# Optimization experiments

Measured on AMD Instinct MI355X. Metric: run time of the kernel, lower is better.

## Reference

```python
import jax
import jax.numpy as jnp
from jax import lax

D_MODEL = 1024
BATCH = 2
SEQ = 16384
DEPTH = 4

CTX_LEN = 256
GRID_W = 64
HEAD_DIM = 64
GROUP_HEADS = 4
GROUP_W = GROUP_HEADS * HEAD_DIM
N_MIXERS = 4
MIX_W = N_MIXERS * GROUP_W
MLA_Q_RANK = 256
MLA_KV_RANK = 128
MLA_NOPE = 64
MLA_ROPE = 32
MLA_V = 64
MLA_BLOCK = 128
RET_CHUNK = 128
NA_KR = 8
NA_KC = 16
SWA_KV_HEADS = 2
SWA_WINDOW = 128
SWA_BLOCK = 128
FFN_HIDDEN = ((8 * D_MODEL + 3 * 256 - 1) // (3 * 256)) * 256
ROPE_THETA = 10000.0
EPS = 1e-6
NEG_INF = -1e30

IN_SIZES = (MLA_Q_RANK, MLA_KV_RANK, MLA_ROPE,
            GROUP_W, GROUP_W, GROUP_W, GROUP_W, GROUP_W,
            GROUP_W, GROUP_W, GROUP_W,
            GROUP_W, SWA_KV_HEADS * HEAD_DIM, SWA_KV_HEADS * HEAD_DIM)
IN_W = sum(IN_SIZES)
IN_SPLIT = tuple(sum(IN_SIZES[:i + 1]) for i in range(len(IN_SIZES) - 1))


def rms_norm(x, g):
    xf = x.astype(jnp.float32)
    y = xf * lax.rsqrt(jnp.mean(xf * xf, axis=-1, keepdims=True) + EPS)
    return (y * g.astype(jnp.float32)).astype(x.dtype)


def head_rms(t):
    return t * lax.rsqrt(jnp.mean(t * t, axis=-1, keepdims=True) + EPS)


def heads(t, h):
    b, n, _ = t.shape
    return t.reshape(b, n, h, -1).transpose(0, 2, 1, 3)


def merge_heads(t):
    b, h, n, d = t.shape
    return t.transpose(0, 2, 1, 3).reshape(b, n, h * d)


def rope_1d(x, pos):
    d = x.shape[-1]
    inv = ROPE_THETA ** (-jnp.arange(0, d, 2, dtype=jnp.float32) / d)
    ang = pos.astype(jnp.float32)[:, None] * inv[None, :]
    cos, sin = jnp.cos(ang), jnp.sin(ang)
    xf = x.astype(jnp.float32)
    x1, x2 = xf[..., : d // 2], xf[..., d // 2:]
    return jnp.concatenate([x1 * cos - x2 * sin, x2 * cos + x1 * sin], axis=-1).astype(x.dtype)


def rope_2d(x, row, col):
    h = x.shape[-1] // 2
    return jnp.concatenate([rope_1d(x[..., :h], row), rope_1d(x[..., h:], col)], axis=-1)


def softmax_attend(q, k, v, scale, sink=None):
    s = jnp.einsum('bhqd,bhkd->bhqk', q, k, preferred_element_type=jnp.float32) * scale
    if sink is not None:
        s = jnp.concatenate([s, jnp.broadcast_to(sink.astype(jnp.float32)[None, :, None, None], s.shape[:-1] + (1,))], axis=-1)
    p = jax.nn.softmax(s, axis=-1)
    if sink is not None:
        p = p[..., :-1]
    return jnp.einsum('bhqk,bhkd->bhqd', p.astype(v.dtype), v)


def mla_mixer(xcq, xckv, xkr, ycq, yckv, ykr, row, col, q_norm, w_uq, kv_norm, w_ukv):
    H = GROUP_HEADS
    scale = (MLA_NOPE + MLA_ROPE) ** -0.5

    def qkv(cq, ckv, kr, rotate):
        q = heads(rms_norm(cq, q_norm) @ w_uq, H)
        kv = heads(rms_norm(ckv, kv_norm) @ w_ukv, H)
        q_nope, q_rope = q[..., :MLA_NOPE], q[..., MLA_NOPE:]
        k_nope, v = kv[..., :MLA_NOPE], kv[..., MLA_NOPE:]
        k_rope = kr[:, None]
        if rotate:
            q_rope = rope_2d(q_rope, row, col)
            k_rope = rope_2d(k_rope, row, col)
        k_rope = jnp.broadcast_to(k_rope, k_nope.shape[:-1] + (MLA_ROPE,))
        return (jnp.concatenate([q_nope, q_rope], axis=-1),
                jnp.concatenate([k_nope, k_rope], axis=-1), v)

    qx, kx, vx = qkv(xcq, xckv, xkr, True)
    qy, ky, vy = qkv(ycq, yckv, ykr, False)
    k_all = jnp.concatenate([kx, ky], axis=2)
    v_all = jnp.concatenate([vx, vy], axis=2)
    B, _, S, dq = qx.shape
    nb = S // MLA_BLOCK
    qb = jnp.moveaxis(qx.reshape(B, H, nb, MLA_BLOCK, dq), 2, 0)
    ob = lax.map(lambda qblk: softmax_attend(qblk, k_all, v_all, scale), qb)
    ox = jnp.moveaxis(ob, 0, 2).reshape(B, H, S, MLA_V)
    oy = softmax_attend(qy, ky, vy, scale)
    return merge_heads(ox), merge_heads(oy)


def retention_scan(q, k, v, log_g, state0):
    B, H, T, _ = q.shape
    C = RET_CHUNK
    n = T // C
    i = jnp.arange(C, dtype=jnp.float32)
    diff = i[:, None] - i[None, :]
    lg = log_g[:, None, None]
    inner_decay = jnp.where(diff >= 0, jnp.exp(lg * jnp.maximum(diff, 0.0)), 0.0)
    q_decay = jnp.exp(lg * (i + 1.0)[:, None])
    k_decay = jnp.exp(lg * (C - 1.0 - i)[:, None])
    chunk_decay = jnp.exp(lg * C)

    def chunks(t):
        return jnp.moveaxis(t.reshape(B, H, n, C, t.shape[-1]), 2, 0)

    def step(state, inp):
        qc, kc, vc = inp
        att = jnp.einsum('bhid,bhjd->bhij', qc, kc) * inner_decay
        out = (jnp.einsum('bhij,bhjd->bhid', att, vc)
               + jnp.einsum('bhid,bhde->bhie', qc, state) * q_decay)
        state = state * chunk_decay + jnp.einsum('bhjd,bhje->bhde', kc * k_decay, vc)
        return state, out

    state, out = lax.scan(step, state0, (chunks(q), chunks(k), chunks(v)))
    return jnp.moveaxis(out, 0, 2).reshape(B, H, T, v.shape[-1]), state


def retention_mixer(xq, xk, xv, xgf, xgb, yq, yk, yv, ygf, ygb, decay, row, col):
    H = GROUP_HEADS
    f32 = jnp.float32
    kscale = HEAD_DIM ** -0.5
    q = rope_2d(heads(xq, H), row, col).astype(f32)
    k = rope_2d(heads(xk, H), row, col).astype(f32) * kscale
    v = heads(xv, H).astype(f32)
    qy = heads(yq, H).astype(f32)
    ky = heads(yk, H).astype(f32) * kscale
    vy = heads(yv, H).astype(f32)
    log_g = jax.nn.log_sigmoid(decay.astype(f32))
    zero = jnp.zeros((q.shape[0], H, HEAD_DIM, HEAD_DIM), f32)
    flip = lambda t: jnp.flip(t, axis=2)
    yf, sf = retention_scan(qy, ky, vy, log_g[0], zero)
    of, _ = retention_scan(q, k, v, log_g[0], sf)
    yb, sb = retention_scan(flip(qy), flip(ky), flip(vy), log_g[1], zero)
    ob, _ = retention_scan(flip(q), flip(k), flip(v), log_g[1], sb)

    def gate_merge(o_f, o_b, gf, gb):
        out = (head_rms(o_f) * jax.nn.silu(heads(gf, H).astype(f32))
               + head_rms(flip(o_b)) * jax.nn.silu(heads(gb, H).astype(f32)))
        return merge_heads(out).astype(gf.dtype)

    return gate_merge(of, ob, xgf, xgb), gate_merge(yf, yb, ygf, ygb)


def na_mixer(xq, xk, xv, yq, yk, yv, rpb):
    B, S, _ = xq.shape
    H, d = GROUP_HEADS, HEAD_DIM
    rows = S // GRID_W
    kr = min(NA_KR, rows)
    scale = d ** -0.5
    q = xq.reshape(B, rows, GRID_W, H, d)
    k = xk.reshape(B, rows, GRID_W, H, d)
    v = xv.reshape(B, rows, GRID_W, H, d)
    r = jnp.arange(rows)
    r0 = jnp.clip(r - kr // 2, 0, rows - kr)
    row_idx = r0[:, None] + jnp.arange(kr)[None, :]
    kg = k[:, row_idx]
    vg = v[:, row_idx]
    c = jnp.arange(GRID_W)
    c0 = jnp.clip(c - NA_KC // 2, 0, GRID_W - NA_KC)
    col_in = (c[None, :] >= c0[:, None]) & (c[None, :] < c0[:, None] + NA_KC)
    dr = row_idx - r[:, None] + NA_KR - 1
    dc = jnp.clip(c[None, :] - c[:, None], -(NA_KC - 1), NA_KC - 1) + NA_KC - 1
    bias = rpb[:, dr[:, None, :, None], dc[None, :, None, :]].astype(jnp.float32)
    s_loc = jnp.einsum('brchd,brkwhd->bhrckw', q, kg, preferred_element_type=jnp.float32) * scale + bias
    s_loc = jnp.where(col_in[:, None, :], s_loc, NEG_INF)
    kyh = yk.reshape(B, -1, H, d)
    vyh = yv.reshape(B, -1, H, d)
    s_ctx = jnp.einsum('brchd,blhd->bhrcl', q, kyh, preferred_element_type=jnp.float32) * scale
    n_loc = kr * GRID_W
    p = jax.nn.softmax(jnp.concatenate([s_loc.reshape(B, H, rows, GRID_W, n_loc), s_ctx], axis=-1), axis=-1)
    p_loc = p[..., :n_loc].reshape(B, H, rows, GRID_W, kr, GRID_W).astype(xv.dtype)
    p_ctx = p[..., n_loc:].astype(xv.dtype)
    ox = (jnp.einsum('bhrckw,brkwhd->brchd', p_loc, vg)
          + jnp.einsum('bhrcl,blhd->brchd', p_ctx, vyh)).reshape(B, S, H * d)
    oy = softmax_attend(heads(yq, H), heads(yk, H), heads(yv, H), scale)
    return ox, merge_heads(oy)


def swa_mixer(xq, xk, xv, yq, yk, yv, sink, row, col):
    B, S, _ = xq.shape
    Hq, Hk = GROUP_HEADS, SWA_KV_HEADS
    G = Hq // Hk
    d = HEAD_DIM
    Bl = SWA_BLOCK
    nb = S // Bl
    scale = d ** -0.5
    q = rope_2d(heads(xq, Hq), row, col)
    k = rope_2d(heads(xk, Hk), row, col)
    v = heads(xv, Hk)
    qb = q.reshape(B, Hk, G, nb, Bl, d)

    def window(t):
        tp = jnp.pad(t, ((0, 0), (0, 0), (Bl, Bl), (0, 0))).reshape(B, Hk, nb + 2, Bl, d)
        return jnp.concatenate([tp[:, :, :-2], tp[:, :, 1:-1], tp[:, :, 2:]], axis=3)

    kw, vw = window(k), window(v)
    qi = jnp.arange(Bl)
    j = jnp.arange(3 * Bl)
    blk = jnp.arange(nb)
    key_pos = (blk[:, None] - 1) * Bl + j[None, :]
    delta = j[None, :] - Bl - qi[:, None]
    valid = (jnp.abs(delta) <= SWA_WINDOW)[None] & ((key_pos >= 0) & (key_pos < S))[:, None, :]
    s_win = jnp.einsum('bkgnqd,bknjd->bkgnqj', qb, kw, preferred_element_type=jnp.float32) * scale
    s_win = jnp.where(valid, s_win, NEG_INF)
    ky = heads(yk, Hk)
    vy = heads(yv, Hk)
    L = ky.shape[2]
    s_ctx = jnp.einsum('bkgnqd,bkld->bkgnql', qb, ky, preferred_element_type=jnp.float32) * scale
    s_sink = jnp.broadcast_to(sink.astype(jnp.float32).reshape(Hk, G, 1, 1, 1), (B, Hk, G, nb, Bl, 1))
    p = jax.nn.softmax(jnp.concatenate([s_win, s_ctx, s_sink], axis=-1), axis=-1)
    ox = (jnp.einsum('bkgnqj,bknjd->bkgnqd', p[..., :3 * Bl].astype(xv.dtype), vw)
          + jnp.einsum('bkgnql,bkld->bkgnqd', p[..., 3 * Bl:3 * Bl + L].astype(xv.dtype), vy))
    ox = ox.reshape(B, Hq, S, d)
    oy = softmax_attend(heads(yq, Hq), jnp.repeat(ky, G, axis=1), jnp.repeat(vy, G, axis=1), scale, sink)
    return merge_heads(ox), merge_heads(oy)


def token_mixers(px, py, row, col, mla_q_norm, mla_w_uq, mla_kv_norm, mla_w_ukv, ret_decay, na_rpb, swa_sink):
    xs = jnp.split(px, IN_SPLIT, axis=-1)
    ys = jnp.split(py, IN_SPLIT, axis=-1)
    mla_x, mla_y = mla_mixer(xs[0], xs[1], xs[2], ys[0], ys[1], ys[2], row, col,
                             mla_q_norm, mla_w_uq, mla_kv_norm, mla_w_ukv)
    ret_x, ret_y = retention_mixer(xs[3], xs[4], xs[5], xs[6], xs[7],
                                   ys[3], ys[4], ys[5], ys[6], ys[7], ret_decay, row, col)
    na_x, na_y = na_mixer(xs[8], xs[9], xs[10], ys[8], ys[9], ys[10], na_rpb)
    swa_x, swa_y = swa_mixer(xs[11], xs[12], xs[13], ys[11], ys[12], ys[13], swa_sink, row, col)
    return (jnp.concatenate([mla_x, ret_x, na_x, swa_x], axis=-1),
            jnp.concatenate([mla_y, ret_y, na_y, swa_y], axis=-1))


def swiglu(h, w1, w3, w2):
    return (jax.nn.silu(h @ w1) * (h @ w3)) @ w2

# ... rest of the reference not shown
```

## Files before the change

kernel.hip:

```cpp
#include <hip/hip_runtime.h>
#include <hip/hip_cooperative_groups.h>
#include <cstdio>
#include <cstdint>
namespace cg = cooperative_groups;

#ifndef MULTI_LAUNCH
#define MULTI_LAUNCH 0
#endif

typedef unsigned short bf16_t;
typedef short bf16x8 __attribute__((ext_vector_type(8)));
typedef short s16x4 __attribute__((ext_vector_type(4)));
typedef float f32x4 __attribute__((ext_vector_type(4)));
typedef float f32x2 __attribute__((ext_vector_type(2)));
typedef __bf16 bf2_t __attribute__((ext_vector_type(2)));
typedef unsigned u32x4 __attribute__((ext_vector_type(4)));
typedef unsigned u32x2 __attribute__((ext_vector_type(2)));
#define MK4(a,b,c,d) ((u32x4){(a),(b),(c),(d)})
#define MK2(a,b) ((u32x2){(a),(b)})

#define NROWS 33280
#define NLAT 32768
#define PW 3072
#define LOG2E 1.4426950408889634f
// ... 129 lines not shown
    int col = cb * 64 + (tid & 63), kp = tid >> 6;
    const float* w = p.ada_w + (size_t)l * 1024 * 6144 + (size_t)(kp * 256) * 6144 + col;
    float a0 = 0.f, a1 = 0.f, a2 = 0.f;
#pragma unroll 8
    for (int k = 0; k < 256; ++k) {
      float wv = w[(size_t)k * 6144];
      a0 += s[kp * 256 + k] * wv; a1 += s[1024 + kp * 256 + k] * wv; a2 += s[2048 + kp * 256 + k] * wv;
    }
    red[(kp * 3 + 0) * 64 + (tid & 63)] = a0; red[(kp * 3 + 1) * 64 + (tid & 63)] = a1; red[(kp * 3 + 2) * 64 + (tid & 63)] = a2;
    __syncthreads();
    if (tid < 192) {
      int v = tid >> 6, cc = tid & 63;
      float sum = red[(0 * 3 + v) * 64 + cc] + red[(1 * 3 + v) * 64 + cc] + red[(2 * 3 + v) * 64 + cc] + red[(3 * 3 + v) * 64 + cc];
      p.mod[(size_t)(l * 3 + v) * 6144 + cb * 64 + cc] = sum + p.ada_b[l * 6144 + cb * 64 + cc];
    }
  }
  if (bid == (nb > 1 ? 1 : 0)) {
    int pos = tid;
    for (int i = 0; i < 16; ++i) {
      float inv = exp2f(-(float)(2 * i) / 32.f * 13.287712379549449f);
      float ang = (float)pos * inv;
      float n = rintf(ang * 0.15915494309189535f);
      float r = fmaf(-n, 6.28318548202514648f, ang); r = fmaf(-n, -1.74845553146951715e-07f, r);
      p.rope64[(pos * 16 + i) * 2] = cosf(r); p.rope64[(pos * 16 + i) * 2 + 1] = sinf(r);
    }
    for (int i = 0; i < 8; ++i) {
      float inv = exp2f(-(float)(2 * i) / 16.f * 13.287712379549449f);
      float ang = (float)pos * inv;
      float n = rintf(ang * 0.15915494309189535f);
      float r = fmaf(-n, 6.28318548202514648f, ang); r = fmaf(-n, -1.74845553146951715e-07f, r);
      p.rope32[(pos * 8 + i) * 2] = cosf(r); p.rope32[(pos * 8 + i) * 2 + 1] = sinf(r);
    }
  }
}

__device__ void norm_phase(const Params& p, int l, int which, int bid, int nb) {
  const int wave = otid() >> 6, lane = otid() & 63;
  const float* g = (which == 0 ? p.norm1_g : p.norm2_g) + l * 1024;
  for (int row = bid * 4 + wave; row < NROWS; row += nb * 4) {
    const float* src = which == 0 ? xsrc(p, l, row) : xrow(p, row);
    const float* md = p.mod + (size_t)(l * 3 + modv(row)) * 6144 + which * 3072;
    f32x4 v[4], g4[4], sh[4], sc[4]; float ss = 0.f;
#pragma unroll
    for (int i = 0; i < 4; ++i) {
      int col = i * 256 + lane * 4;
      v[i] = *(const f32x4*)(src + col); g4[i] = *(const f32x4*)(g + col); sh[i] = *(const f32x4*)(md + col); sc[i] = *(const f32x4*)(md + 1024 + col);
    }
#pragma unroll
    for (int i = 0; i < 4; ++i) ss += v[i][0] * v[i][0] + v[i][1] * v[i][1] + v[i][2] * v[i][2] + v[i][3] * v[i][3];
    ss = wave_sum(ss);
    float rinv = rsqrtf(ss * (1.f / 1024.f) + 1e-6f);
#pragma unroll
    for (int i = 0; i < 4; ++i) {
      int col = i * 256 + lane * 4;
      f32x4 y;
#pragma unroll
      for (int j = 0; j < 4; ++j) y[j] = (v[i][j] * rinv * g4[i][j]) * (1.f + sc[i][j]) + sh[i][j];
      *(u32x2*)(p.ACT + (size_t)row * 1024 + col) = MK2(pack2(y[0], y[1]), pack2(y[2], y[3]));
    }
  }
}

__device__ void final_norm_phase(const Params& p, int bid, int nb) {
  const int wave = otid() >> 6, lane = otid() & 63;
  for (int row = bid * 4 + wave; row < NLAT; row += nb * 4) {
    float* src = p.out + (size_t)row * 1024;
    f32x4 v[4]; float ss = 0.f;
#pragma unroll
    for (int i = 0; i < 4; ++i) { v[i] = *(const f32x4*)(src + i * 256 + lane * 4); ss += v[i][0] * v[i][0] + v[i][1] * v[i][1] + v[i][2] * v[i][2] + v[i][3] * v[i][3]; }
    ss = wave_sum(ss);
    float rinv = rsqrtf(ss * (1.f / 1024.f) + 1e-6f);
#pragma unroll
    for (int i = 0; i < 4; ++i) {
      int col = i * 256 + lane * 4;
      f32x4 g4 = *(const f32x4*)(p.final_g + col);
      f32x4 y;
#pragma unroll
      for (int j = 0; j < 4; ++j) y[j] = v[i][j] * rinv * g4[j];
      *(f32x4*)(src + col) = y;
    }
  }
}

#define GSTR 64
template <class Epi>
__device__ __forceinline__ void gemm_tile(const bf16_t* __restrict__ A, int lda, const bf16_t* __restrict__ Bt, int ldb, int K, int m0, int n0,
                                          const Epi& epi, char* lds) {
  bf16_t* As = (bf16_t*)lds;
  bf16_t* Bs = As + 2 * 128 * GSTR;
  const int tid = otid(), wave = tid >> 6, lane = tid & 63, wm = wave >> 1, wn = wave & 1, lr = lane & 15, quad = lane >> 4;
  const int lrow = tid >> 3, lch = tid & 7, wch = lch ^ (lrow & 7);
  rsrc_t gar = mkbuf(A + (size_t)m0 * lda), gbr = mkbuf(Bt + (size_t)n0 * ldb);
  unsigned aoff[4], boff[4];
#pragma unroll
  for (int i = 0; i < 4; ++i) { aoff[i] = (unsigned)((lrow + 32 * i) * lda + lch * 8) * 2u; boff[i] = (unsigned)((lrow + 32 * i) * ldb + lch * 8) * 2u; }
  u32x4 ra0[4], rb0[4], ra1[4], rb1[4];
  f32x4 acc[4][4];
#pragma unroll
  for (int i = 0; i < 4; ++i)
#pragma unroll
    for (int j = 0; j < 4; ++j) acc[i][j] = (f32x4){0.f, 0.f, 0.f, 0.f};
  const int nk = K >> 6;
#pragma unroll
  for (int i = 0; i < 4; ++i) { ra0[i] = bload16(gar, aoff[i], 0); rb0[i] = bload16(gbr, boff[i], 0); }
#pragma unroll
  for (int i = 0; i < 4; ++i) { ra1[i] = bload16(gar, aoff[i], 128u); rb1[i] = bload16(gbr, boff[i], 128u); }
  __syncthreads();
#pragma unroll
  for (int i = 0; i < 4; ++i) { *(u32x4*)(As + (lrow + 32 * i) * GSTR + wch * 8) = ra0[i]; *(u32x4*)(Bs + (lrow + 32 * i) * GSTR + wch * 8) = rb0[i]; }
  __syncthreads();
  const int rsw = (quad ^ (lr & 7)) * 8;
  const bf16_t* as0 = As + (wm * 64 + lr) * GSTR;
  const bf16_t* bs0 = Bs + (wn * 64 + lr) * GSTR;
#define GEMM_COMPUTE(BUF)                                                                                         \
  {                                                                                                               \
    const bf16_t* as = as0 + (BUF) * 128 * GSTR;                                                                  \
    const bf16_t* bs = bs0 + (BUF) * 128 * GSTR;                                                                  \
    _Pragma("unroll") for (int ks = 0; ks < 2; ++ks) {                                                            \
      bf16x8 af[4], bfr[4];                                                                                       \
      _Pragma("unroll") for (int i = 0; i < 4; ++i) {                                                             \
        af[i] = *(const bf16x8*)(as + i * 16 * GSTR + (rsw ^ (ks * 32)));                                         \
        bfr[i] = *(const bf16x8*)(bs + i * 16 * GSTR + (rsw ^ (ks * 32)));                                        \
      }                                                                                                           \
      _Pragma("unroll") for (int mi = 0; mi < 4; ++mi)                                                            \
        _Pragma("unroll") for (int ni = 0; ni < 4; ++ni) acc[mi][ni] = mfma16(bfr[ni], af[mi], acc[mi][ni]);      \
    }                                                                                                             \
  }
  for (int kt = 0; kt < nk; kt += 2) {
    if (kt + 2 < nk) {
      const unsigned so = (unsigned)(kt + 2) * 128u;
#pragma unroll
      for (int i = 0; i < 4; ++i) { ra0[i] = bload16(gar, aoff[i], so); rb0[i] = bload16(gbr, boff[i], so); }
    }
    GEMM_COMPUTE(0)
#pragma unroll
    for (int i = 0; i < 4; ++i) { *(u32x4*)(As + 128 * GSTR + (lrow + 32 * i) * GSTR + wch * 8) = ra1[i]; *(u32x4*)(Bs + 128 * GSTR + (lrow + 32 * i) * GSTR + wch * 8) = rb1[i]; }
    __syncthreads();
    if (kt + 3 < nk) {
      const unsigned so = (unsigned)(kt + 3) * 128u;
#pragma unroll
      for (int i = 0; i < 4; ++i) { ra1[i] = bload16(gar, aoff[i], so); rb1[i] = bload16(gbr, boff[i], so); }
    }
    GEMM_COMPUTE(1)
    if (kt + 2 < nk) {
#pragma unroll
      for (int i = 0; i < 4; ++i) { *(u32x4*)(As + (lrow + 32 * i) * GSTR + wch * 8) = ra0[i]; *(u32x4*)(Bs + (lrow + 32 * i) * GSTR + wch * 8) = rb0[i]; }
    }
    __syncthreads();
  }
#undef GEMM_COMPUTE
  epi(acc, m0 + wm * 64, n0 + wn * 64, lr, quad);
}

__device__ __forceinline__ void tile_coord(int t, int nN, int& pm, int& pn) {
  const int nM = 260, GM = 8;
  int gsz = GM * nN; int g = t / gsz, r = t % gsz; int fm = g * GM; int gm = min(GM, nM - fm);
  pm = fm + (r % gm); pn = r / gm;
}
__device__ __forceinline__ int xcd_tile(int round, int bid, int nb) { return round * nb + (bid & 7) * (nb >> 3) + (bid >> 3); }

struct EpiWin {
  bf16_t* P;
  __device__ __forceinline__ void operator()(f32x4 (&acc)[4][4], int mb, int nbs, int lr, int quad) const {
#pragma unroll
    for (int mi = 0; mi < 4; ++mi) {
      bf16_t* rp = P + (size_t)(mb + mi * 16 + lr) * PW + nbs + quad * 4;
#pragma unroll
      for (int ni = 0; ni < 4; ++ni) *(u32x2*)(rp + ni * 16) = MK2(pack2(acc[mi][ni][0], acc[mi][ni][1]), pack2(acc[mi][ni][2], acc[mi][ni][3]));
    }
  }
};

struct EpiResid {
  const Params* p; int l; int goff; int use_src;
  __device__ __forceinline__ void operator()(f32x4 (&acc)[4][4], int mb, int nbs, int lr, int quad) const {
#pragma unroll
    for (int mi = 0; mi < 4; ++mi) {
      int row = mb + mi * 16 + lr;
      const float* gate = p->mod + (size_t)(l * 3 + modv(row)) * 6144 + goff;
      const float* src = use_src ? xsrc(*p, l, row) : xrow(*p, row);
      float* dst = xrow(*p, row);
#pragma unroll
      for (int ni = 0; ni < 4; ++ni) {
        int col = nbs + ni * 16 + quad * 4;
        f32x4 g4 = *(const f32x4*)(gate + col), x4 = *(const f32x4*)(src + col);
#pragma unroll
        for (int j = 0; j < 4; ++j) x4[j] += g4[j] * acc[mi][ni][j];
        *(f32x4*)(dst + col) = x4;
      }
    }
  }
};

struct EpiFfn1 {
  bf16_t* U;
  __device__ __forceinline__ void operator()(f32x4 (&acc)[4][4], int mb, int nbs, int lr, int quad) const {
#pragma unroll
    for (int mi = 0; mi < 4; ++mi) {
      int row = mb + mi * 16 + lr;
#pragma unroll
      for (int pr = 0; pr < 2; ++pr) {
        int ucol = ((nbs + pr * 32) >> 5) * 16 + quad * 4;
        float u[4];
#pragma unroll
        for (int j = 0; j < 4; ++j) u[j] = silu_f(acc[mi][2 * pr][j]) * acc[mi][2 * pr + 1][j];
        *(u32x2*)(U + (size_t)row * 2816 + ucol) = MK2(pack2(u[0], u[1]), pack2(u[2], u[3]));
      }
    }
  }
};

struct EpiUq {
  const Params* p;
  __device__ __forceinline__ void operator()(f32x4 (&acc)[4][4], int mb, int nbs, int lr, int quad) const {
#pragma unroll
    for (int mi = 0; mi < 4; ++mi) {
      int row = mb + mi * 16 + lr;
      const bf16_t* cq = p->P + (size_t)row * PW + C_CQ + quad * 64;
      float ss = 0.f;
#pragma unroll
      for (int i = 0; i < 8; ++i) {
        u32x4 w = *(const u32x4*)(cq + i * 8);
        float a;
        a = lo_f(w.x); ss += a * a; a = hi_f(w.x); ss += a * a; a = lo_f(w.y); ss += a * a; a = hi_f(w.y); ss += a * a;
        a = lo_f(w.z); ss += a * a; a = hi_f(w.z); ss += a * a; a = lo_f(w.w); ss += a * a; a = hi_f(w.w); ss += a * a;
      }
      ss += __shfl_xor(ss, 16); ss += __shfl_xor(ss, 32);
      float rinv = rsqrtf(ss * (1.f / 256.f) + 1e-6f);
      bool latent = row < NLAT;
      int tok = row & 16383, prow = tok >> 6, pcol = tok & 63;
#pragma unroll
      for (int ni = 0; ni < 4; ++ni) {
        int col = nbs + ni * 16 + quad * 4;
        int sub = ((nbs >> 4) + ni) % 6;
        float v[4];
#pragma unroll
        for (int j = 0; j < 4; ++j) v[j] = acc[mi][ni][j] * rinv;
        if (sub >= 4) {
          float o[4];
#pragma unroll
          for (int j = 0; j < 4; ++j) o[j] = __shfl_xor(v[j], 32);
          if (latent) {
            int pos = sub == 4 ? prow : pcol;
#pragma unroll
            for (int j = 0; j < 4; ++j) {
              int i = (quad & 1) * 4 + j;
              float cs = p->rope32[(pos * 8 + i) * 2], sn = p->rope32[(pos * 8 + i) * 2 + 1];
              v[j] = quad < 2 ? v[j] * cs - o[j] * sn : v[j] * cs + o[j] * sn;
            }
          }
        }
        *(u32x2*)(p->Qm + (size_t)row * 384 + col) = MK2(pack2(v[0], v[1]), pack2(v[2], v[3]));
      }
    }
  }
};

__device__ __forceinline__ void mla_key_of_row(int row, int& b, int& key) {
  if (row < NLAT) { b = row >> 14; key = row & 16383; } else { b = (row - NLAT) >> 8; key = 16384 + ((row - NLAT) & 255); }
}

struct EpiUkv {
  const Params* p;
  __device__ __forceinline__ void operator()(f32x4 (&acc)[4][4], int mb, int nbs, int lr, int quad) const {
    int h = nbs >> 7, isv = (nbs >> 6) & 1;
#pragma unroll
    for (int mi = 0; mi < 4; ++mi) {
      int row = mb + mi * 16 + lr;
      const bf16_t* ck = p->P + (size_t)row * PW + C_CKV + quad * 32;
      float ss = 0.f;
#pragma unroll
      for (int i = 0; i < 4; ++i) {
        u32x4 w = *(const u32x4*)(ck + i * 8);
        float a;
        a = lo_f(w.x); ss += a * a; a = hi_f(w.x); ss += a * a; a = lo_f(w.y); ss += a * a; a = hi_f(w.y); ss += a * a;
        a = lo_f(w.z); ss += a * a; a = hi_f(w.z); ss += a * a; a = lo_f(w.w); ss += a * a; a = hi_f(w.w); ss += a * a;
      }
      ss += __shfl_xor(ss, 16); ss += __shfl_xor(ss, 32);
      float rinv = rsqrtf(ss * (1.f / 128.f) + 1e-6f);
      int b, key; mla_key_of_row(row, b, key);
      size_t kidx = (size_t)(b * 4 + h) * 16640 + key;
      bf16_t* dst = isv ? p->Vm + kidx * 64 : p->Km + kidx * 96;
#pragma unroll
      for (int ni = 0; ni < 4; ++ni) {
        f32x4 a = acc[mi][ni];
        *(u32x2*)(dst + ni * 16 + quad * 4) = MK2(pack2(a[0] * rinv, a[1] * rinv), pack2(a[2] * rinv, a[3] * rinv));
      }
    }
  }
};

__device__ __forceinline__ void rope64_pair_vals(const bf16_t* base, int pr, int prow, int pcol, const float* rope64, bool rotate, float (&o1)[8], float (&o2)[8], int& c0) {
  c0 = pr < 2 ? pr : pr + 2;
  int pos = pr < 2 ? prow : pcol, i0 = (pr & 1) * 8;
  u32x4 a = *(const u32x4*)(base + c0 * 8), b = *(const u32x4*)(base + (c0 + 2) * 8);
  unsigned aw[4] = {a.x, a.y, a.z, a.w}, bw[4] = {b.x, b.y, b.z, b.w};
#pragma unroll
  for (int e = 0; e < 8; ++e) {
    float x1 = (e & 1) ? hi_f(aw[e >> 1]) : lo_f(aw[e >> 1]);
    float x2 = (e & 1) ? hi_f(bw[e >> 1]) : lo_f(bw[e >> 1]);
    if (rotate) {
      float cs = rope64[(pos * 16 + i0 + e) * 2], sn = rope64[(pos * 16 + i0 + e) * 2 + 1];
      o1[e] = x1 * cs - x2 * sn; o2[e] = x2 * cs + x1 * sn;
    } else { o1[e] = x1; o2[e] = x2; }
  }
}
__device__ __forceinline__ u32x4 pack8(const float (&o)[8]) { return MK4(pack2(o[0], o[1]), pack2(o[2], o[3]), pack2(o[4], o[5]), pack2(o[6], o[7])); }

#define VSTR 80
__device__ void ret_prep_item(const Params& p, int l, int c, int h, char* lds) {
  bf16_t* vL = (bf16_t*)lds;
  bf16_t* kfL = vL + 128 * VSTR;
  bf16_t* kbL = kfL + 128 * VSTR;
  const int tid = otid(), wave = tid >> 6, lane = tid & 63, lr = lane & 15, quad = lane >> 4;
  const bool latent = c < 256;
  const int r0 = c * 128;
  float df = p.ret_decay[l * 8 + h], db = p.ret_decay[l * 8 + 4 + h];
  float lgf = -log1pf(__expf(-df)) * LOG2E, lgb = -log1pf(__expf(-db)) * LOG2E;
  __syncthreads();
#pragma unroll
  for (int i = 0; i < 2; ++i) {
    int idx = tid + 256 * i, r = idx >> 2, pr = idx & 3;
    int row = r0 + r, tok = row & 16383, prow = tok >> 6, pcol = tok & 63;
    bf16_t* kb = p.P + (size_t)row * PW + C_RK + h * 64;
    float o1[8], o2[8]; int c0;
    rope64_pair_vals(kb, pr, prow, pcol, p.rope64, latent, o1, o2, c0);
    if (latent) { *(u32x4*)(kb + c0 * 8) = pack8(o1); *(u32x4*)(kb + (c0 + 2) * 8) = pack8(o2); }
    float wf = exp2f(lgf * (float)(127 - r)) * 0.125f, wb = exp2f(lgb * (float)r) * 0.125f;
    float t1[8], t2[8];
#pragma unroll
    for (int e = 0; e < 8; ++e) { t1[e] = o1[e] * wf; t2[e] = o2[e] * wf; }
    *(u32x4*)(kfL + r * VSTR + c0 * 8) = pack8(t1); *(u32x4*)(kfL + r * VSTR + (c0 + 2) * 8) = pack8(t2);
#pragma unroll
    for (int e = 0; e < 8; ++e) { t1[e] = o1[e] * wb; t2[e] = o2[e] * wb; }
    *(u32x4*)(kbL + r * VSTR + c0 * 8) = pack8(t1); *(u32x4*)(kbL + r * VSTR + (c0 + 2) * 8) = pack8(t2);
    if (latent) {
      bf16_t* qb = p.P + (size_t)row * PW + C_RQ + h * 64;
      rope64_pair_vals(qb, pr, prow, pcol, p.rope64, true, o1, o2, c0);
      *(u32x4*)(qb + c0 * 8) = pack8(o1); *(u32x4*)(qb + (c0 + 2) * 8) = pack8(o2);
    }
  }
#pragma unroll
  for (int i = 0; i < 4; ++i) {
    int idx = tid + 256 * i, r = idx >> 3, ch = idx & 7;
    *(u32x4*)(vL + r * VSTR + ch * 8) = *(const u32x4*)(p.P + (size_t)(r0 + r) * PW + C_RV + h * 64 + ch * 8);
  }
  __syncthreads();
  f32x4 acc[2][4];
#pragma unroll
  for (int d = 0; d < 2; ++d)
#pragma unroll
// ... 349 lines not shown
  __device__ __forceinline__ float operator()(int t, int qi, int kj, float s) const {
    int j = t * 64 + kj; int df = dir == 0 ? qi - j : j - qi;
    return df >= 0 ? s * 0.125f * __builtin_amdgcn_exp2f(lg * (float)df) : 0.f; } };

__device__ void ret_out_item(const Params& p, int l, int c, int h, char* lds) {
  const int lane = otid() & 63, wave = otid() >> 6, lr = lane & 15, quad = lane >> 4;
  int r0 = c * 128;
  bf16x8 qf[2][2];
  load_q<2>(qf, p.P + (size_t)r0 * PW + C_RQ + h * 64, PW);
  f32x4 res[4][2];
#pragma unroll
  for (int dt = 0; dt < 4; ++dt) { res[dt][0] = (f32x4){0.f, 0.f, 0.f, 0.f}; res[dt][1] = (f32x4){0.f, 0.f, 0.f, 0.f}; }
  TileContig tf{p.P + (size_t)r0 * PW + C_RK + h * 64, p.P + (size_t)r0 * PW + C_RV + h * 64, (size_t)64 * PW, (size_t)64 * PW};
#pragma unroll 1
  for (int dir = 0; dir < 2; ++dir) {
    float d = p.ret_decay[l * 8 + dir * 4 + h];
    float lg = -log1pf(__expf(-d)) * LOG2E;
    f32x4 o[4][2]; float m[2] = {0.f, 0.f}, ls[2] = {0.f, 0.f};
#pragma unroll
    for (int dt = 0; dt < 4; ++dt) { o[dt][0] = (f32x4){0.f, 0.f, 0.f, 0.f}; o[dt][1] = (f32x4){0.f, 0.f, 0.f, 0.f}; }
    rsrc_t str = mkbuf(p.St + ((size_t)(dir * 260 + c) * 4 + h) * 4096);
#pragma unroll
    for (int ks = 0; ks < 2; ++ks)
#pragma unroll
      for (int et = 0; et < 4; ++et) {
        bf16x8 af = __builtin_bit_cast(bf16x8, bload16(str, (unsigned)(lr * 64 + quad * 8) * 2u, (unsigned)(et * 16 * 64 + ks * 32) * 2u));
        o[et][0] = mfma16(af, qf[0][ks], o[et][0]);
        o[et][1] = mfma16(af, qf[1][ks], o[et][1]);
      }
#pragma unroll
    for (int qt = 0; qt < 2; ++qt) {
      int i = wave * 32 + qt * 16 + lr;
      float qdec = exp2f(lg * (float)(dir == 0 ? i + 1 : 128 - i));
#pragma unroll
      for (int et = 0; et < 4; ++et)
#pragma unroll
        for (int j = 0; j < 4; ++j) o[et][qt][j] *= qdec;
    }
    __builtin_amdgcn_sched_barrier(0);
    RetMask mk{lg, dir};
    attn_core<64, false, false>(qf, 2, tf, PW, PW, mk, o, m, ls, lds);
    __builtin_amdgcn_sched_barrier(0);
#pragma unroll
    for (int qt = 0; qt < 2; ++qt) {
      int i = wave * 32 + qt * 16 + lr;
      float ss = 0.f;
#pragma unroll
      for (int et = 0; et < 4; ++et)
#pragma unroll
        for (int j = 0; j < 4; ++j) { float v = o[et][qt][j]; ss += v * v; }
      ss += __shfl_xor(ss, 16); ss += __shfl_xor(ss, 32);
      float rinv = rsqrtf(ss * (1.f / 64.f) + 1e-6f);
      rsrc_t gpr = mkbuf(p.P + (size_t)r0 * PW + (dir == 0 ? C_RGF : C_RGB) + h * 64);
      unsigned goff = (unsigned)(i * PW + quad * 4) * 2u;
#pragma unroll
      for (int et = 0; et < 4; ++et) {
        u32x2 gw = bload8(gpr, goff, et * 32);
        float g0 = lo_f(gw.x), g1 = hi_f(gw.x), g2 = lo_f(gw.y), g3 = hi_f(gw.y);
        res[et][qt][0] += o[et][qt][0] * rinv * silu_f(g0);
        res[et][qt][1] += o[et][qt][1] * rinv * silu_f(g1);
        res[et][qt][2] += o[et][qt][2] * rinv * silu_f(g2);
        res[et][qt][3] += o[et][qt][3] * rinv * silu_f(g3);
      }
    }
  }
#pragma unroll
  for (int qt = 0; qt < 2; ++qt) {
    bf16_t* rp = p.ACT + (size_t)(r0 + wave * 32 + qt * 16 + lr) * 1024 + 256 + h * 64 + quad * 4;
#pragma unroll
    for (int et = 0; et < 4; ++et)
      *(u32x2*)(rp + et * 16) = MK2(pack2(res[et][qt][0], res[et][qt][1]), pack2(res[et][qt][2], res[et][qt][3]));
  }
}


#define XB_TMO      128
#define XB_XCNT(j)  (256  + 64 * (j))
#define XB_XSUB(j)  (1280 + 64 * (j))
#define XB_XGEN(j)  (2304 + 64 * (j))
#define XB_TOP      3328
#define XB_TOPGEN   3392
#define XCD_BAR_WORDS 3456
#define XB_SPIN_CAP (1u << 20)
#define LAS __attribute__((address_space(3)))
__device__ __forceinline__ unsigned xb_ld(unsigned* p)              { return __hip_atomic_load(p, __ATOMIC_RELAXED, __HIP_MEMORY_SCOPE_AGENT); }
__device__ __forceinline__ unsigned xb_add(unsigned* p, unsigned v) { return __hip_atomic_fetch_add(p, v, __ATOMIC_RELAXED, __HIP_MEMORY_SCOPE_AGENT); }
__device__ __forceinline__ unsigned xb_xcc_id() { return (unsigned)__builtin_amdgcn_s_getreg((3 << 11) | 20) & 0xFu; }
#define XB_SPIN(cond, bar) do { unsigned _sp = 0; while (cond) { __builtin_amdgcn_s_sleep(1); \
    if ((++_sp & 255u) == 0u) { if (xb_ld(&(bar)[XB_TMO])) break; if (_sp > XB_SPIN_CAP) { atomicAdd(&(bar)[XB_TMO], 1u); break; } } } } while (0)
struct XcdBarrier { unsigned* bar; unsigned x; volatile LAS unsigned* st; };
__device__ __forceinline__ XcdBarrier xcd_barrier_post(unsigned* bar, volatile LAS unsigned* st) {
    XcdBarrier b; b.bar = bar; b.x = xb_xcc_id(); b.st = st;
    if (threadIdx.x == 0) (void)xb_add(&bar[XB_XCNT(b.x)], 1u);
    return b;
}
__device__ __forceinline__ void xcd_barrier_complete(unsigned* bar, unsigned x, unsigned& nloc, unsigned& nx) {
    const unsigned G = gridDim.x * gridDim.y * gridDim.z;
    unsigned sum, cnt, mine, sp = 0u;
    for (;;) {
        sum = 0u; cnt = 0u; mine = 0u;
#pragma unroll
        for (unsigned j = 0; j < 16; ++j) { const unsigned c = xb_ld(&bar[XB_XCNT(j)]); sum += c; cnt += (c > 0u) ? 1u : 0u; mine = (j == x) ? c : mine; }
        if (sum == G) break;
        __builtin_amdgcn_s_sleep(1);
        if ((++sp & 255u) == 0u) { if (xb_ld(&bar[XB_TMO])) break; if (sp > XB_SPIN_CAP) { atomicAdd(&bar[XB_TMO], 1u); break; } }
    }
    nloc = mine > 0u ? mine : 1u; nx = cnt > 0u ? cnt : 1u;
}
__device__ __forceinline__ void xcd_barrier(const XcdBarrier& b) {
    asm volatile("s_waitcnt vmcnt(0)" ::: "memory");
    __syncthreads();
    if (threadIdx.x == 0) {
        unsigned* bar = b.bar;
        __builtin_amdgcn_s_waitcnt(0);
        unsigned nloc = b.st[0], nx = b.st[1];
        if (nloc == 0u) { xcd_barrier_complete(bar, b.x, nloc, nx); b.st[0] = nloc; b.st[1] = nx; }
        const unsigned old = xb_add(&bar[XB_XSUB(b.x)], 1u);
        const unsigned gen = old / nloc;
        if (old + 1u == (gen + 1u) * nloc) {
            __builtin_amdgcn_fence(__ATOMIC_RELEASE, "agent");
            asm volatile("s_waitcnt vmcnt(0)" ::: "memory");
            const unsigned og = xb_add(&bar[XB_TOP], 1u);
            const unsigned tg = og / nx;
            if (og + 1u == (tg + 1u) * nx) xb_add(&bar[XB_TOPGEN], 1u);
            else XB_SPIN(xb_ld(&bar[XB_TOPGEN]) == tg, bar);
            __builtin_amdgcn_fence(__ATOMIC_ACQUIRE, "agent");
            xb_add(&bar[XB_XGEN(b.x)], 1u);
            asm volatile("s_waitcnt vmcnt(0)" ::: "memory");
        } else {
            XB_SPIN(xb_ld(&bar[XB_XGEN(b.x)]) == gen, bar);
            __builtin_amdgcn_fence(__ATOMIC_ACQUIRE, "agent");
            asm volatile("s_waitcnt vmcnt(0)" ::: "memory");
        }
    }
    __syncthreads();
}

__device__ void run_phase(const Params& p, int ph, int bid, int nb, char* lds) {
#ifndef CM
#define CM 0xff
#endif
#ifndef PH_MASK
#define PH_MASK 0xfffff
#endif
  if (ph == 0) { if (PH_MASK & (1<<9)) prologue_phase(p, bid, nb, lds); return; }
  if (ph == 37) { if (PH_MASK & (1<<10)) final_norm_phase(p, bid, nb); return; }
  const int l = (ph - 1) / 9, sp = (ph - 1) % 9;
  const bf16_t* W = p.W + (size_t)l * W_LAYER;
  if (!((PH_MASK >> sp) & 1)) return;
  switch (sp) {
    case 0: norm_phase(p, l, 0, bid, nb); break;
    case 1: {
      EpiWin epi{p.P};
      for (int rd = 0;; ++rd) { int t = xcd_tile(rd, bid, nb); if (t >= 260 * 24) break; int pm, pn; tile_coord(t, 24, pm, pn); gemm_tile(p.ACT, 1024, W + WO_IN, 1024, 1024, pm * 128, pn * 128, epi, lds); }
    } break;
    case 2: {
      EpiUq eq{&p}; EpiUkv ekv{&p};
      const int n0 = 260 * 4, n1 = n0 + 260 * 4, n2 = n1 + 260 * 3, n3 = n2 + 256;
      for (int t = bid; t < n3; t += nb) {
        if (t < n0) ret_prep_item(p, l, t >> 2, t & 3, lds);
        else if (t < n1) { int u = t - n0, pm = u >> 2, h = u & 3; gemm_tile(p.P + C_CKV, PW, W + WO_UKV, 128, 128, pm * 128, h * 128, ekv, lds); mla_krope_item(p, pm * 128, h); }
        else if (t < n2) { int u = t - n1, pm = u / 3, pn = u % 3; gemm_tile(p.P + C_CQ, PW, W + WO_UQ, 256, 256, pm * 128, pn * 128, eq, lds); }
        else swa_rope_item(p, t - n2);
      }
    } break;
    case 3: {
      int* slot = (int*)(lds + LDS_BYTES - 16);
      if (bid < 64) { if (CM & 2) ret_scan_item(p, l, bid >> 2, bid & 3); }
      const int x = bid & 7;
      for (int pass = 0; pass < 8; ++pass) {
        const int cmb = (x + pass) & 7;
        for (;;) {
          __syncthreads();
          if (otid() == 0) *slot = (int)atomicAdd(p.bar + 8 + l * 8 + cmb, 1u);
          __syncthreads();
          const int q = *slot;
          if (q >= 128) break;
          if (CM & 1) mla_item(p, cmb >> 2, cmb & 3, q, false, lds);
        }
      }
      const int n1 = 1024, n2 = n1 + 1024, n3 = n2 + 16, n4 = n3 + 16, n5 = n4 + 16;
      for (;;) {
        __syncthreads();
        if (otid() == 0) *slot = (int)atomicAdd(p.bar + l, 1u);
        __syncthreads();
        const int t = *slot;
        if (t >= n5) break;
        if (t < n1) { int u = t; if (CM & 4) na_item(p, l, u >> 9, (u >> 7) & 3, u & 127, lds); }
        else if (t < n2) { int u = t - n1; if (CM & 16) swa_item(p, l, u >> 9, (u >> 7) & 3, u & 127, false, lds); }
        else if (t < n3) { int u = t - n2; if (CM & 1) mla_item(p, u >> 3, (u >> 1) & 3, u & 1, true, lds); }
        else if (t < n4) { int u = t - n3; if (CM & 8) na_ctx_item(p, u >> 3, (u >> 1) & 3, u & 1, lds); }
        else { int u = t - n4; if (CM & 16) swa_item(p, l, u >> 3, (u >> 1) & 3, u & 1, true, lds); }
      }
    } break;
    case 4: for (int t = bid; t < 260 * 4; t += nb) ret_out_item(p, l, t >> 2, t & 3, lds); break;
    case 5: {
      EpiResid epi{&p, l, 2048, 1};
      for (int rd = 0;; ++rd) { int t = xcd_tile(rd, bid, nb); if (t >= (l == 3 ? 256 : 260) * 8) break; int pm, pn; tile_coord(t, 8, pm, pn); gemm_tile(p.ACT, 1024, W + WO_OUT, 1024, 1024, pm * 128, pn * 128, epi, lds); }
    } break;
    case 6: norm_phase(p, l, 1, bid, nb); break;
    case 7: {
      EpiFfn1 epi{p.P};
      for (int rd = 0;; ++rd) { int t = xcd_tile(rd, bid, nb); if (t >= (l == 3 ? 256 : 260) * 44) break; int pm, pn; tile_coord(t, 44, pm, pn); gemm_tile(p.ACT, 1024, W + WO_13, 1024, 1024, pm * 128, pn * 128, epi, lds); }
    } break;
    case 8: {
      EpiResid epi{&p, l, 5120, 0};
      for (int rd = 0;; ++rd) { int t = xcd_tile(rd, bid, nb); if (t >= (l == 3 ? 256 : 260) * 8) break; int pm, pn; tile_coord(t, 8, pm, pn); gemm_tile(p.P, 2816, W + WO_2, 2816, 2816, pm * 128, pn * 128, epi, lds); }
    } break;
  }
}

__global__ void __launch_bounds__(256, 2) mega_kernel(Params p, int ph_lo, int ph_hi) {
  __shared__ __attribute__((aligned(16))) char lds[LDS_BYTES];
  __shared__ u32x4 xb_words;
#ifndef REP_MASK
#define REP_MASK 0
#endif
  if (ph_lo < 0) cg::this_grid().sync();
  if (threadIdx.x == 0) xb_words = (u32x4){0u, 0u, 0u, 0u};
  __syncthreads();
  XcdBarrier xb; xb.bar = p.bar; xb.x = 0; xb.st = (volatile LAS unsigned*)&xb_words;
  if (ph_hi - ph_lo > 1) xb = xcd_barrier_post(p.bar, (volatile LAS unsigned*)&xb_words);
  for (int ph = ph_lo; ph < ph_hi; ++ph) {
    const int reps = (REP_MASK && ph >= 1 && ph <= 36 && ((REP_MASK >> ((ph - 1) % 9)) & 1)) ? 2 : 1;
    for (int r = 0; r < reps; ++r) {
      run_phase(p, ph, blockIdx.x, gridDim.x, lds);
      if (r + 1 < reps || ph + 1 < ph_hi) xcd_barrier(xb);
#ifdef EXTRA_SYNC
      for (int e = 0; e < EXTRA_SYNC; ++e) xcd_barrier(xb);
#endif
    }
  }
}

extern "C" void kernel_launch(void* const* d_in, const int* in_sizes, int n_in, void* d_out, int out_size, void* d_ws, size_t ws_size,
                              hipStream_t stream) {
  Params p{};
  const float** f = (const float**)&p;
  for (int i = 0; i < 21; ++i) f[i] = (const float*)d_in[i];
  p.out = (float*)d_out;
  char* w = (char*)d_ws; size_t off = 0;
  auto take = [&](size_t bytes) { char* r = w + off; off += (bytes + 255) & ~(size_t)255; return r; };
  p.Y = (float*)take((size_t)512 * 1024 * 4);
  p.ACT = (bf16_t*)take((size_t)NROWS * 1024 * 2);
  p.P = (bf16_t*)take((size_t)NROWS * PW * 2);
  p.Qm = (bf16_t*)take((size_t)NROWS * 384 * 2);
  p.Km = (bf16_t*)take((size_t)8 * 16640 * 96 * 2);
  p.Vm = (bf16_t*)take((size_t)8 * 16640 * 64 * 2);
  p.Ksum = (float*)take((size_t)2 * 260 * 4 * 4096 * 4);
  p.St = (bf16_t*)take((size_t)2 * 260 * 4 * 4096 * 2);
  p.W = (bf16_t*)take((size_t)4 * W_LAYER * 2);
  p.mod = (float*)take((size_t)4 * 3 * 6144 * 4);
  p.rope64 = (float*)take(256 * 16 * 2 * 4);
  p.rope32 = (float*)take(256 * 8 * 2 * 4);
  p.bar = (unsigned*)take(XCD_BAR_WORDS * 4);
  if (off > ws_size) { fprintf(stderr, "workspace too small: need %zu have %zu\n", off, ws_size); return; }
#if MULTI_LAUNCH
  for (int ph = 0; ph < 38; ++ph) hipLaunchKernelGGL(mega_kernel, dim3(512), dim3(256), 0, stream, p, ph, ph + 1);
#else
  static int grid_blocks = 0;
  if (!grid_blocks) {
    int dev = 0, cus = 0, per_cu = 0;
    hipGetDevice(&dev);
    hipDeviceGetAttribute(&cus, hipDeviceAttributeMultiprocessorCount, dev);
    hipOccupancyMaxActiveBlocksPerMultiprocessor(&per_cu, mega_kernel, 256, 0);
    if (per_cu > 2) per_cu = 2;
    grid_blocks = cus * per_cu;
  }
  hipMemsetAsync(p.bar, 0, XCD_BAR_WORDS * 4, stream);
  int lo = 0, hi = 38;
  void* args[] = {&p, &lo, &hi};
  hipError_t e = hipLaunchCooperativeKernel((void*)mega_kernel, dim3(grid_blocks), dim3(256), args, 0, stream);
  if (e != hipSuccess) fprintf(stderr, "cooperative launch failed: %s (grid %d)\n", hipGetErrorString(e), grid_blocks);
#endif
}
```

Baseline: 10.91 ms.

## Use 256x128 GEMM tiles for dense projections and fold retention output into mixer phase

Adds a 256x128 GEMM tile variant (8x4 MFMA accumulators per wave, two-stage LDS double buffer with a 32-wide K step) and uses it for the input, output and both FFN projections over the latent rows, with the leftover context rows handled by the old 128x128 tile. Epilogues are templated on the number of row fragments. Separately, the retention output items move into the dynamic work queue of the mixer phase, gated by a counter that the scan blocks increment when they finish, and the standalone phase with its grid barrier is skipped. The larger tile raises operand reuse but roughly doubles accumulator registers, which risks spills or lower occupancy. The new flag wait adds a spin loop with a timeout.

```diff
diff --git a/kernel.hip b/kernel.hip
--- a/kernel.hip
+++ b/kernel.hip
@@ -305,6 +305,96 @@
   epi(acc, m0 + wm * 64, n0 + wn * 64, lr, quad);
 }
 
+#define BSTG (256 * 32 + 128 * 32)
+template <class Epi>
+__device__ __forceinline__ void gemm_big_tile(const bf16_t* __restrict__ A, int lda, const bf16_t* __restrict__ Bt, int ldb, int K, int m0, int n0,
+                                              const Epi& epi, char* lds) {
+  bf16_t* L = (bf16_t*)lds;
+  const int tid = otid(), wave = tid >> 6, lane = tid & 63, wm = wave >> 1, wn = wave & 1, lr = lane & 15, quad = lane >> 4;
+  const int lrow = tid >> 2, lch = tid & 3;
+  const int gsw = (0x1320 >> (((tid >> 4) & 3) * 4)) & 3;
+  const int wpos = (lrow * 32 + ((lch ^ gsw) * 8));
+  rsrc_t gar = mkbuf(A + (size_t)m0 * lda), gbr = mkbuf(Bt + (size_t)n0 * ldb);
+  unsigned aoff[4], boff[2];
+#pragma unroll
+  for (int i = 0; i < 4; ++i) aoff[i] = (unsigned)((lrow + 64 * i) * lda + lch * 8) * 2u;
+#pragma unroll
+  for (int i = 0; i < 2; ++i) boff[i] = (unsigned)((lrow + 64 * i) * ldb + lch * 8) * 2u;
+  u32x4 ra0[4], rb0[2], ra1[4], rb1[2];
+  f32x4 acc[8][4];
+#pragma unroll
+  for (int i = 0; i < 8; ++i)
+#pragma unroll
+    for (int j = 0; j < 4; ++j) acc[i][j] = (f32x4){0.f, 0.f, 0.f, 0.f};
+  const int nk = K >> 5;
+#pragma unroll
+  for (int i = 0; i < 4; ++i) ra0[i] = bload16(gar, aoff[i], 0);
+#pragma unroll
+  for (int i = 0; i < 2; ++i) rb0[i] = bload16(gbr, boff[i], 0);
+#pragma unroll
+  for (int i = 0; i < 4; ++i) ra1[i] = bload16(gar, aoff[i], 64u);
+#pragma unroll
+  for (int i = 0; i < 2; ++i) rb1[i] = bload16(gbr, boff[i], 64u);
+  __syncthreads();
+#pragma unroll
+  for (int i = 0; i < 4; ++i) *(u32x4*)(L + wpos + i * 64 * 32) = ra0[i];
+#pragma unroll
+  for (int i = 0; i < 2; ++i) *(u32x4*)(L + 256 * 32 + wpos + i * 64 * 32) = rb0[i];
+  __syncthreads();
+  const int rsw = (quad ^ ((0x1320 >> (((lr >> 2) & 3) * 4)) & 3)) * 8;
+  const bf16_t* as0 = L + (wm * 128 + lr) * 32 + rsw;
+  const bf16_t* bs0 = L + 256 * 32 + (wn * 64 + lr) * 32 + rsw;
+#define BIG_FRAGS(ST)                                                                                             \
+    bf16x8 af[8], bfr[4];                                                                                         \
+    _Pragma("unroll") for (int i = 0; i < 4; ++i) bfr[i] = *(const bf16x8*)(bs0 + (ST) * BSTG + i * 16 * 32);    \
+    _Pragma("unroll") for (int i = 0; i < 8; ++i) af[i] = *(const bf16x8*)(as0 + (ST) * BSTG + i * 16 * 32);
+#define BIG_MMA(LO, HI)                                                                                           \
+    _Pragma("unroll") for (int mi = LO; mi < HI; ++mi)                                                            \
+      _Pragma("unroll") for (int ni = 0; ni < 4; ++ni) acc[mi][ni] = mfma16(bfr[ni], af[mi], acc[mi][ni]);
+  for (int kt = 0; kt < nk; kt += 2) {
+    if (kt + 2 < nk) {
+      const unsigned so = (unsigned)(kt + 2) * 64u;
+#pragma unroll
+      for (int i = 0; i < 4; ++i) ra0[i] = bload16(gar, aoff[i], so);
+#pragma unroll
+      for (int i = 0; i < 2; ++i) rb0[i] = bload16(gbr, boff[i], so);
+    }
+    {
+      BIG_FRAGS(0)
+      BIG_MMA(0, 4)
+#pragma unroll
+      for (int i = 0; i < 4; ++i) *(u32x4*)(L + BSTG + wpos + i * 64 * 32) = ra1[i];
+#pragma unroll
+      for (int i = 0; i < 2; ++i) *(u32x4*)(L + BSTG + 256 * 32 + wpos + i * 64 * 32) = rb1[i];
+      BIG_MMA(4, 8)
+    }
+    __syncthreads();
+    if (kt + 3 < nk) {
+      const unsigned so = (unsigned)(kt + 3) * 64u;
+#pragma unroll
+      for (int i = 0; i < 4; ++i) ra1[i] = bload16(gar, aoff[i], so);
+#pragma unroll
+      for (int i = 0; i < 2; ++i) rb1[i] = bload16(gbr, boff[i], so);
+    }
+    {
+      BIG_FRAGS(1)
+      BIG_MMA(0, 4)
+      if (kt + 2 < nk) {
+#pragma unroll
+        for (int i = 0; i < 4; ++i) *(u32x4*)(L + wpos + i * 64 * 32) = ra0[i];
+#pragma unroll
+        for (int i = 0; i < 2; ++i) *(u32x4*)(L + 256 * 32 + wpos + i * 64 * 32) = rb0[i];
+      }
+      BIG_MMA(4, 8)
+    }
+    __syncthreads();
+  }
+#undef BIG_FRAGS
+#undef BIG_MMA
+  epi(acc, m0 + wm * 128, n0 + wn * 64, lr, quad);
+}
+__device__ __forceinline__ void big_coord(int t, int nN, int& pm, int& pn) { int gsz = 4 * nN; int g = t / gsz, r = t % gsz; pm = g * 4 + (r & 3); pn = r >> 2; }
+
 __device__ __forceinline__ void tile_coord(int t, int nN, int& pm, int& pn) {
   const int nM = 260, GM = 8;
   int gsz = GM * nN; int g = t / gsz, r = t % gsz; int fm = g * GM; int gm = min(GM, nM - fm);
@@ -314,9 +404,10 @@
 
 struct EpiWin {
   bf16_t* P;
-  __device__ __forceinline__ void operator()(f32x4 (&acc)[4][4], int mb, int nbs, int lr, int quad) const {
-#pragma unroll
-    for (int mi = 0; mi < 4; ++mi) {
+  template <int NMI>
+  __device__ __forceinline__ void operator()(f32x4 (&acc)[NMI][4], int mb, int nbs, int lr, int quad) const {
+#pragma unroll
+    for (int mi = 0; mi < NMI; ++mi) {
       bf16_t* rp = P + (size_t)(mb + mi * 16 + lr) * PW + nbs + quad * 4;
 #pragma unroll
       for (int ni = 0; ni < 4; ++ni) *(u32x2*)(rp + ni * 16) = MK2(pack2(acc[mi][ni][0], acc[mi][ni][1]), pack2(acc[mi][ni][2], acc[mi][ni][3]));
@@ -326,9 +417,10 @@
 
 struct EpiResid {
   const Params* p; int l; int goff; int use_src;
-  __device__ __forceinline__ void operator()(f32x4 (&acc)[4][4], int mb, int nbs, int lr, int quad) const {
-#pragma unroll
-    for (int mi = 0; mi < 4; ++mi) {
+  template <int NMI>
+  __device__ __forceinline__ void operator()(f32x4 (&acc)[NMI][4], int mb, int nbs, int lr, int quad) const {
+#pragma unroll
+    for (int mi = 0; mi < NMI; ++mi) {
       int row = mb + mi * 16 + lr;
       const float* gate = p->mod + (size_t)(l * 3 + modv(row)) * 6144 + goff;
       const float* src = use_src ? xsrc(*p, l, row) : xrow(*p, row);
@@ -347,9 +439,10 @@
 
 struct EpiFfn1 {
   bf16_t* U;
-  __device__ __forceinline__ void operator()(f32x4 (&acc)[4][4], int mb, int nbs, int lr, int quad) const {
-#pragma unroll
-    for (int mi = 0; mi < 4; ++mi) {
+  template <int NMI>
+  __device__ __forceinline__ void operator()(f32x4 (&acc)[NMI][4], int mb, int nbs, int lr, int quad) const {
+#pragma unroll
+    for (int mi = 0; mi < NMI; ++mi) {
       int row = mb + mi * 16 + lr;
 #pragma unroll
       for (int pr = 0; pr < 2; ++pr) {
@@ -1005,7 +1098,8 @@
     case 0: norm_phase(p, l, 0, bid, nb); break;
     case 1: {
       EpiWin epi{p.P};
-      for (int rd = 0;; ++rd) { int t = xcd_tile(rd, bid, nb); if (t >= 260 * 24) break; int pm, pn; tile_coord(t, 24, pm, pn); gemm_tile(p.ACT, 1024, W + WO_IN, 1024, 1024, pm * 128, pn * 128, epi, lds); }
+      for (int rd = 0;; ++rd) { int t = xcd_tile(rd, bid, nb); if (t >= 128 * 24) break; int pm, pn; big_coord(t, 24, pm, pn); gemm_big_tile(p.ACT, 1024, W + WO_IN, 1024, 1024, pm * 256, pn * 128, epi, lds); }
+      for (int u = bid; u < 4 * 24; u += nb) gemm_tile(p.ACT, 1024, W + WO_IN, 1024, 1024, (256 + u / 24) * 128, (u % 24) * 128, epi, lds);
     } break;
     case 2: {
       EpiUq eq{&p}; EpiUkv ekv{&p};
@@ -1019,7 +1113,13 @@
     } break;
     case 3: {
       int* slot = (int*)(lds + LDS_BYTES - 16);
-      if (bid < 64) { if (CM & 2) ret_scan_item(p, l, bid >> 2, bid & 3); }
+      if (bid < 64) {
+        if (CM & 2) ret_scan_item(p, l, bid >> 2, bid & 3);
+        asm volatile("s_waitcnt vmcnt(0)" ::: "memory");
+        __syncthreads();
+        if (otid() == 0) { __builtin_amdgcn_fence(__ATOMIC_RELEASE, "agent"); asm volatile("s_waitcnt vmcnt(0)" ::: "memory"); xb_add(p.bar + 40 + l, 1u); }
+      }
+      bool scan_ready = false;
       const int x = bid & 7;
       for (int pass = 0; pass < 8; ++pass) {
         const int cmb = (x + pass) & 7;
@@ -1032,33 +1132,46 @@
           if (CM & 1) mla_item(p, cmb >> 2, cmb & 3, q, false, lds);
         }
       }
-      const int n1 = 1024, n2 = n1 + 1024, n3 = n2 + 16, n4 = n3 + 16, n5 = n4 + 16;
+      const int n1 = 1024, n2 = n1 + 1024, n3 = n2 + 16, n4 = n3 + 16, n5 = n4 + 16, n6 = n5 + 1040;
       for (;;) {
         __syncthreads();
         if (otid() == 0) *slot = (int)atomicAdd(p.bar + l, 1u);
         __syncthreads();
         const int t = *slot;
-        if (t >= n5) break;
+        if (t >= n6) break;
         if (t < n1) { int u = t; if (CM & 4) na_item(p, l, u >> 9, (u >> 7) & 3, u & 127, lds); }
         else if (t < n2) { int u = t - n1; if (CM & 16) swa_item(p, l, u >> 9, (u >> 7) & 3, u & 127, false, lds); }
         else if (t < n3) { int u = t - n2; if (CM & 1) mla_item(p, u >> 3, (u >> 1) & 3, u & 1, true, lds); }
         else if (t < n4) { int u = t - n3; if (CM & 8) na_ctx_item(p, u >> 3, (u >> 1) & 3, u & 1, lds); }
-        else { int u = t - n4; if (CM & 16) swa_item(p, l, u >> 3, (u >> 1) & 3, u & 1, true, lds); }
+        else if (t < n5) { int u = t - n4; if (CM & 16) swa_item(p, l, u >> 3, (u >> 1) & 3, u & 1, true, lds); }
+        else {
+          if (!scan_ready) {
+            if (otid() == 0) { unsigned sp = 0; while (xb_ld(p.bar + 40 + l) < 64u && ++sp < (1u << 22)) __builtin_amdgcn_s_sleep(2); }
+            __syncthreads();
+            __builtin_amdgcn_fence(__ATOMIC_ACQUIRE, "agent");
+            asm volatile("s_waitcnt vmcnt(0)" ::: "memory");
+            scan_ready = true;
+          }
+          int u = t - n5; ret_out_item(p, l, u >> 2, u & 3, lds);
+        }
       }
     } break;
-    case 4: for (int t = bid; t < 260 * 4; t += nb) ret_out_item(p, l, t >> 2, t & 3, lds); break;
+    case 4: break;
     case 5: {
       EpiResid epi{&p, l, 2048, 1};
-      for (int rd = 0;; ++rd) { int t = xcd_tile(rd, bid, nb); if (t >= (l == 3 ? 256 : 260) * 8) break; int pm, pn; tile_coord(t, 8, pm, pn); gemm_tile(p.ACT, 1024, W + WO_OUT, 1024, 1024, pm * 128, pn * 128, epi, lds); }
+      for (int rd = 0;; ++rd) { int t = xcd_tile(rd, bid, nb); if (t >= 128 * 8) break; int pm, pn; big_coord(t, 8, pm, pn); gemm_big_tile(p.ACT, 1024, W + WO_OUT, 1024, 1024, pm * 256, pn * 128, epi, lds); }
+      if (l < 3) for (int u = bid; u < 4 * 8; u += nb) gemm_tile(p.ACT, 1024, W + WO_OUT, 1024, 1024, (256 + (u >> 3)) * 128, (u & 7) * 128, epi, lds);
     } break;
     case 6: norm_phase(p, l, 1, bid, nb); break;
     case 7: {
       EpiFfn1 epi{p.P};
-      for (int rd = 0;; ++rd) { int t = xcd_tile(rd, bid, nb); if (t >= (l == 3 ? 256 : 260) * 44) break; int pm, pn; tile_coord(t, 44, pm, pn); gemm_tile(p.ACT, 1024, W + WO_13, 1024, 1024, pm * 128, pn * 128, epi, lds); }
+      for (int rd = 0;; ++rd) { int t = xcd_tile(rd, bid, nb); if (t >= 128 * 44) break; int pm, pn; big_coord(t, 44, pm, pn); gemm_big_tile(p.ACT, 1024, W + WO_13, 1024, 1024, pm * 256, pn * 128, epi, lds); }
+      if (l < 3) for (int u = bid; u < 4 * 44; u += nb) gemm_tile(p.ACT, 1024, W + WO_13, 1024, 1024, (256 + u / 44) * 128, (u % 44) * 128, epi, lds);
     } break;
     case 8: {
       EpiResid epi{&p, l, 5120, 0};
-      for (int rd = 0;; ++rd) { int t = xcd_tile(rd, bid, nb); if (t >= (l == 3 ? 256 : 260) * 8) break; int pm, pn; tile_coord(t, 8, pm, pn); gemm_tile(p.P, 2816, W + WO_2, 2816, 2816, pm * 128, pn * 128, epi, lds); }
+      for (int rd = 0;; ++rd) { int t = xcd_tile(rd, bid, nb); if (t >= 128 * 8) break; int pm, pn; big_coord(t, 8, pm, pn); gemm_big_tile(p.P, 2816, W + WO_2, 2816, 2816, pm * 256, pn * 128, epi, lds); }
+      if (l < 3) for (int u = bid; u < 4 * 8; u += nb) gemm_tile(p.P, 2816, W + WO_2, 2816, 2816, (256 + (u >> 3)) * 128, (u & 7) * 128, epi, lds);
     } break;
   }
 }
@@ -1075,6 +1188,7 @@
   XcdBarrier xb; xb.bar = p.bar; xb.x = 0; xb.st = (volatile LAS unsigned*)&xb_words;
   if (ph_hi - ph_lo > 1) xb = xcd_barrier_post(p.bar, (volatile LAS unsigned*)&xb_words);
   for (int ph = ph_lo; ph < ph_hi; ++ph) {
+    if (ph >= 1 && ph <= 36 && (ph - 1) % 9 == 4) continue;
     const int reps = (REP_MASK && ph >= 1 && ph <= 36 && ((REP_MASK >> ((ph - 1) % 9)) & 1)) ? 2 : 1;
     for (int r = 0; r < reps; ++r) {
       run_phase(p, ph, blockIdx.x, gridDim.x, lds);
```

Result: faster. 10.53 ms (-3.5%).
